# Performance work log

Hardware: AMD Instinct MI355X
Metric: run time of the kernel (lower is better)

## Reference

```python
"""Hybrid bidirectional encoder trunk: 2 layers of parallel head-group token mixing.

Each layer: adaLN-modulated RMSNorm -> ONE combined input projection whose columns are
partitioned among four mixers (Fourier / 2-D neighbourhood attention / bidirectional
retention / Conformer convolution), each with its own SiLU gate path -> concatenation
over head groups -> ONE output projection -> adaLN gate -> residual add. Final RMSNorm.

Inputs:  x (BATCH, SEQ, D_MODEL) float32, c (BATCH, D_MODEL) float32, plus per-layer
         parameters stacked along a leading DEPTH axis.
Output:  (BATCH, SEQ, D_MODEL)
"""
import jax, jax.numpy as jnp
from jax import lax

D_MODEL = 2048
BATCH = 2
SEQ = 4096
DEPTH = 2

GRID_W = 64
D_MIX = D_MODEL
N_MIXERS = 4
D_GROUP = D_MIX // N_MIXERS
HEAD_DIM = 64
N_NA_HEADS = D_GROUP // HEAD_DIM
N_RET_HEADS = D_GROUP // HEAD_DIM
N_FFT_GROUPS = 4
FFT_GROUP_DIM = D_GROUP // N_FFT_GROUPS
NA_KH_MAX = 8
NA_KW = 16
RET_CHUNK = 128
CONV_WIDTH = 31
ROPE_BASE = 10000.0
EPS = 1e-6
N_IN_PIECES = 13
D_IN = N_IN_PIECES * D_GROUP


def _rmsnorm(x, g):
    xf = x.astype(jnp.float32)
    ms = jnp.mean(xf * xf, axis=-1, keepdims=True)
    return (xf * lax.rsqrt(ms + EPS)).astype(x.dtype) * g


def _fourier_mix(u, w_fft):
    """FNet mixing: Re(2-D DFT over (positions, channels of each 128-wide group)), then linear map."""
    B, S, _ = u.shape
    uf = u.astype(jnp.float32).reshape(B, S, N_FFT_GROUPS, FFT_GROUP_DIM)
    y = jnp.real(jnp.fft.fft2(uf, axes=(1, 3), norm="ortho"))
    return y.reshape(B, S, D_GROUP).astype(u.dtype) @ w_fft


def _neighbourhood_attention(q, k, v, rel_bias):
    """2-D neighbourhood attention over the (ROWS, GRID_W) grid.
    q, k, v: (B, S, D_GROUP); rel_bias: (H, 2*NA_KH_MAX-1, 2*NA_KW-1).
    Key/value rows are gathered per query grid row; the column window is a band."""
    B, S, _ = q.shape
    rows = S // GRID_W
    kh = min(NA_KH_MAX, rows)

    def grid(t):
        return t.reshape(B, rows, GRID_W, N_NA_HEADS, HEAD_DIM)

    qg = grid(q) * (HEAD_DIM ** -0.5)
    kg, vg = grid(k), grid(v)
    r = jnp.arange(rows)
    row_start = jnp.clip(r - kh // 2, 0, rows - kh)
    key_rows = row_start[:, None] + jnp.arange(kh)[None, :]
    kb = kg[:, key_rows]
    vb = vg[:, key_rows]
    col = jnp.arange(GRID_W)
    col_start = jnp.clip(col - NA_KW // 2, 0, GRID_W - NA_KW)
    rel_c = col[None, :] - col_start[:, None]
    col_in = (rel_c >= 0) & (rel_c < NA_KW)
    dc = col[None, :] - col[:, None]
    dr = key_rows - r[:, None]
    bias = rel_bias[:, (dr + NA_KH_MAX - 1)[:, :, None, None],
                    jnp.clip(dc + NA_KW - 1, 0, 2 * NA_KW - 2)[None, None]]
    bias = bias.transpose(0, 1, 3, 2, 4)
    s = jnp.einsum('brqhd,brakhd->bhrqak', qg, kb).astype(jnp.float32)
    s = s + bias[None].astype(jnp.float32)
    s = jnp.where(col_in[:, None, :], s, -jnp.inf)
    p = jax.nn.softmax(s.reshape(B, N_NA_HEADS, rows, GRID_W, kh * GRID_W), axis=-1)
    p = p.reshape(B, N_NA_HEADS, rows, GRID_W, kh, GRID_W).astype(v.dtype)
    o = jnp.einsum('bhrqak,brakhd->brqhd', p, vb)
    return o.reshape(B, S, D_GROUP)


def _rotary(t):
    """Rotary relative-position rotation for retention q/k. t: (B, H, S, Dh) float32."""
    S = t.shape[2]
    half = HEAD_DIM // 2
    inv = ROPE_BASE ** (-jnp.arange(half, dtype=jnp.float32) / half)
    ang = jnp.arange(S, dtype=jnp.float32)[:, None] * inv[None, :]
    cos, sin = jnp.cos(ang), jnp.sin(ang)
    t1, t2 = t[..., :half], t[..., half:]
    return jnp.concatenate([t1 * cos - t2 * sin, t1 * sin + t2 * cos], axis=-1)


def _retention_direction(q, k, v, log_gamma, include_diag):
    """Chunkwise-recurrent retention in one direction. q,k,v: (B,H,S,Dh) f32; log_gamma: (H,)."""
    B, H, S, Dh = q.shape
    C = RET_CHUNK
    n = S // C
    qc = q.reshape(B, H, n, C, Dh)
    kc = k.reshape(B, H, n, C, Dh)
    vc = v.reshape(B, H, n, C, Dh)
    idx = jnp.arange(C, dtype=jnp.float32)
    diff = idx[:, None] - idx[None, :]
    mask = (diff >= 0) if include_diag else (diff > 0)
    lg = log_gamma[:, None, None]
    d_intra = jnp.where(mask, jnp.exp(lg * jnp.where(mask, diff, 0.0)), 0.0)
    scores = jnp.einsum('bhnid,bhnjd->bhnij', qc, kc) * d_intra[None, :, None]
    o_intra = jnp.einsum('bhnij,bhnjd->bhnid', scores, vc)
    k_decay = jnp.exp(log_gamma[:, None] * (C - 1 - idx)[None, :])
    kv = jnp.einsum('bhnjd,bhnje->nbhde', kc * k_decay[None, :, None, :, None], vc)
    chunk_decay = jnp.exp(log_gamma * C)[None, :, None, None]

    def step(state, kv_n):
        return chunk_decay * state + kv_n, state

    _, prev = lax.scan(step, jnp.zeros((B, H, Dh, Dh), jnp.float32), kv)
    q_decay = jnp.exp(log_gamma[:, None] * (idx + 1.0)[None, :])
    o_cross = jnp.einsum('bhnid,nbhde->bhnie', qc * q_decay[None, :, None, :, None], prev)
    return (o_intra + o_cross).reshape(B, H, S, Dh)


def _retention(q, k, v, logit_fwd, logit_bwd):
    """Bidirectional multi-scale retention: forward scan (incl. diagonal) + backward scan
    (strictly later positions) with separate decays, then per-head RMSNorm."""
    B, S, _ = q.shape

    def heads(t):
        return t.astype(jnp.float32).reshape(B, S, N_RET_HEADS, HEAD_DIM).transpose(0, 2, 1, 3)

    qh = _rotary(heads(q)) * (HEAD_DIM ** -0.5)
    kh = _rotary(heads(k))
    vh = heads(v)
    lf = jax.nn.log_sigmoid(logit_fwd.astype(jnp.float32))
    lb = jax.nn.log_sigmoid(logit_bwd.astype(jnp.float32))
    fwd = _retention_direction(qh, kh, vh, lf, True)
    bwd = _retention_direction(qh[:, :, ::-1], kh[:, :, ::-1], vh[:, :, ::-1], lb, False)[:, :, ::-1]
    o = fwd + bwd
    o = o * lax.rsqrt(jnp.mean(o * o, axis=-1, keepdims=True) + EPS)
    return o.transpose(0, 2, 1, 3).reshape(B, S, D_GROUP).astype(q.dtype)


def _conformer_conv(a, b, conv_w, conv_b, ln_g, ln_b, w_pw):
    """GLU -> centred depthwise conv (width 31) -> LayerNorm over channels -> swish -> pointwise."""
    u = a * jax.nn.sigmoid(b)
    y = lax.conv_general_dilated(
        u, conv_w[:, None, :].astype(u.dtype), window_strides=(1,),
        padding=[(CONV_WIDTH // 2, CONV_WIDTH // 2)],
        dimension_numbers=('NWC', 'WIO', 'NWC'), feature_group_count=D_GROUP) + conv_b
    yf = y.astype(jnp.float32)
    mu = jnp.mean(yf, axis=-1, keepdims=True)
    var = jnp.mean((yf - mu) ** 2, axis=-1, keepdims=True)
    y = ((yf - mu) * lax.rsqrt(var + EPS)).astype(u.dtype) * ln_g + ln_b
    return jax.nn.silu(y) @ w_pw


def setup_inputs(seed: int = 0) -> dict:
    key = jax.random.key(seed)
    ks = jax.random.split(key, 17)
    f32 = jnp.float32
    nrm = lambda k, shape, s: jax.random.normal(k, shape, f32) * s
    gam = 1.0 - 2.0 ** (-5.0 - jnp.arange(N_RET_HEADS, dtype=f32))
    ret_logit0 = jnp.log(gam) - jnp.log1p(-gam)
    return {
        "x": nrm(ks[0], (BATCH, SEQ, D_MODEL), 1.0),
        "c": nrm(ks[1], (BATCH, D_MODEL), 1.0),
        "norm_g": 1.0 + nrm(ks[2], (DEPTH, D_MODEL), 0.01),
        "w_ada": nrm(ks[3], (DEPTH, D_MODEL, 3 * D_MODEL), 0.5 * D_MODEL ** -0.5),
        "b_ada": nrm(ks[4], (DEPTH, 3 * D_MODEL), 0.01),
        "w_in": nrm(ks[5], (DEPTH, D_MODEL, D_IN), D_MODEL ** -0.5),
        "w_fft": nrm(ks[6], (DEPTH, D_GROUP, D_GROUP), D_GROUP ** -0.5),
        "na_rel_bias": nrm(ks[7], (DEPTH, N_NA_HEADS, 2 * NA_KH_MAX - 1, 2 * NA_KW - 1), 0.02),
        "ret_logit_fwd": ret_logit0[None] + nrm(ks[8], (DEPTH, N_RET_HEADS), 0.01),
        "ret_logit_bwd": ret_logit0[None] + nrm(ks[9], (DEPTH, N_RET_HEADS), 0.01),
        "conv_w": nrm(ks[10], (DEPTH, CONV_WIDTH, D_GROUP), CONV_WIDTH ** -0.5),
        "conv_b": nrm(ks[11], (DEPTH, D_GROUP), 0.01),
        "conv_ln_g": 1.0 + nrm(ks[12], (DEPTH, D_GROUP), 0.01),
        "conv_ln_b": nrm(ks[13], (DEPTH, D_GROUP), 0.01),
        "conv_w_pw": nrm(ks[14], (DEPTH, D_GROUP, D_GROUP), D_GROUP ** -0.5),
        "w_out": nrm(ks[15], (DEPTH, D_MIX, D_MODEL), D_MIX ** -0.5),
        "final_g": 1.0 + nrm(ks[16], (D_MODEL,), 0.01),
    }


def reference(x, c, norm_g, w_ada, b_ada, w_in, w_fft, na_rel_bias, ret_logit_fwd, ret_logit_bwd,
              conv_w, conv_b, conv_ln_g, conv_ln_b, conv_w_pw, w_out, final_g):
    c_act = jax.nn.silu(c)
    for l in range(DEPTH):
        mod = c_act @ w_ada[l] + b_ada[l]
        shift, scale, gate = jnp.split(mod, 3, axis=-1)
        h = _rmsnorm(x, norm_g[l]) * (1.0 + scale[:, None, :]) + shift[:, None, :]
        z = h @ w_in[l]
        (f_x, f_g, na_q, na_k, na_v, na_g, r_q, r_k, r_v, r_g,
         cv_a, cv_b, cv_g) = jnp.split(z, N_IN_PIECES, axis=-1)
        o_fft = _fourier_mix(f_x, w_fft[l]) * jax.nn.silu(f_g)
        o_na = _neighbourhood_attention(na_q, na_k, na_v, na_rel_bias[l]) * jax.nn.silu(na_g)
        o_ret = _retention(r_q, r_k, r_v, ret_logit_fwd[l], ret_logit_bwd[l]) * jax.nn.silu(r_g)
        o_cv = _conformer_conv(cv_a, cv_b, conv_w[l], conv_b[l], conv_ln_g[l], conv_ln_b[l],
                               conv_w_pw[l]) * jax.nn.silu(cv_g)
        y = jnp.concatenate([o_fft, o_na, o_ret, o_cv], axis=-1) @ w_out[l]
        x = x + gate[:, None, :] * y
    return _rmsnorm(x, final_g)
```

## Files before the change

kernel.hip:

```cpp
#include <hip/hip_runtime.h>
#include <hip/hip_cooperative_groups.h>
#include <cstdio>
#include <cstdint>
namespace cg = cooperative_groups;

#ifndef ONE_LAUNCH
#define ONE_LAUNCH 1
#endif

__device__ __forceinline__ int obid() { int b = (int)blockIdx.x; asm volatile("" : "+s"(b)); return b; }
__device__ __forceinline__ int otid() { int t; asm volatile("v_mov_b32 %0, %1" : "=v"(t) : "v"(threadIdx.x)); return t; }
namespace pg8 {
#define PG8_LAS __attribute__((address_space(3)))
typedef unsigned short bf16_t;
typedef short bf16x8 __attribute__((ext_vector_type(8)));
typedef float f32x4 __attribute__((ext_vector_type(4)));
typedef unsigned u32x4 __attribute__((ext_vector_type(4)));
constexpr int BM = 256, BK = 64, HALF = 128, HTB = HALF * BK * 2, STAGE_BYTES = 8 * HTB, NXCD = 8, WGM = 8;

__host__ __device__ __forceinline__ int lds_byte(int r, int c) { const int st = (r >> 4) * 2 + (c >> 5), rr = r & 15, cc = c & 31, ob = rr * 64 + cc * 2; return st * 1024 + (ob ^ (((ob >> 9) & 1) << 5)); }
__host__ __device__ __forceinline__ void stage_rc(int b, int& R, int& C) { const int st = b / 1024, sb = b % 1024, swz = sb ^ (((sb >> 9) & 1) << 5); R = (st >> 1) * 16 + swz / 64; C = (st & 1) * 32 + (swz % 64) / 2; }
__host__ __device__ __forceinline__ int perm32(int rho) { const int n = rho >> 4, i = rho & 15; return 8 * (i >> 2) + 4 * n + (i & 3); }

struct Unit { int pm, pn, aux, pad; const char* A; const char* B; };
// ... 85 lines not shown
        cur = nxt; cA = nA; cB = nB; ++ui;
        if constexpr (ALIGN_EPI) { if (wr == 1) PG8_BAR; }
    }
    PG8_WAIT_V(0);
    if constexpr (!ALIGN_EPI) { if (wr == 0) PG8_BAR; }
    PG8_BAR;
#undef PG8_SA
#undef PG8_SB
#undef PG8_STAGE
#undef PG8_LDA
#undef PG8_LDB
#undef PG8_MMA
#undef PG8_WAIT_V
#undef PG8_WAIT_L
#undef PG8_BAR
#undef PG8_SCHED
}
}

typedef unsigned short bf16;
typedef float f32x4 __attribute__((ext_vector_type(4)));
typedef unsigned u32x4 __attribute__((ext_vector_type(4)));
typedef unsigned u32x2 __attribute__((ext_vector_type(2)));
constexpr int NB = 2, SEQ = 4096, DM = 2048, MTOK = NB * SEQ, DIN = 6656, DG = 512, NL = 2;
constexpr int LDS_BYTES = 147456;
constexpr int NTHR = 512;

constexpr int WROWS = 7680;
constexpr size_t WS_WIN = 0;
constexpr size_t WS_WOUT = WS_WIN + (size_t)NL * WROWS * DM * 2;
constexpr size_t WS_WCS = WS_WOUT + (size_t)NL * DM * DM * 2;
constexpr size_t WS_WFXB = WS_WCS + (size_t)NL * 1024 * DG * 2;
constexpr size_t WS_WPW = WS_WFXB + (size_t)NL * DM * DG * 2;
constexpr size_t WS_DFT = WS_WPW + (size_t)NL * DG * DG * 2;
constexpr size_t WS_ROPE = WS_DFT + (size_t)SEQ * 2 * SEQ * 2;
constexpr size_t WS_MOD = WS_ROPE + (size_t)SEQ * 32 * 8;
constexpr size_t WS_U = WS_MOD + 131072;
constexpr size_t WS_PART = WS_U + (size_t)MTOK * DM * 2;
constexpr size_t WS_Z = WS_U + (size_t)4 * MTOK * DG * 4;
constexpr size_t WS_PQT = WS_Z + (size_t)MTOK * DIN * 2;
constexpr size_t WS_CVH = WS_PQT + (size_t)NB * DG * 2 * SEQ * 2;
constexpr size_t WS_CAT = WS_CVH + (size_t)MTOK * DG * 2;
constexpr size_t WS_KV = WS_CAT + (size_t)MTOK * DM * 2;
constexpr size_t WS_BAR = WS_KV + (size_t)2 * NB * 8 * 32 * 4096 * 4;
constexpr size_t WS_END = WS_BAR + 16384;

struct Params {
    const float* x; const float* c; const float* norm_g; const float* w_ada; const float* b_ada; const float* w_in; const float* w_fft; const float* na_bias;
    const float* rl_f; const float* rl_b; const float* conv_w; const float* conv_b; const float* ln_g; const float* ln_b; const float* w_pw; const float* w_out; const float* final_g;
    float* out; unsigned char* ws; int ph_lo, ph_hi;
};

#if defined(__HIP_DEVICE_COMPILE__)
typedef const __attribute__((address_space(4))) Params* KParams;
__device__ __forceinline__ KParams kparams() { KParams k = (KParams)__builtin_amdgcn_kernarg_segment_ptr(); asm volatile("" : "+s"(k)); return k; }
#else
typedef const Params* KParams;
__device__ __forceinline__ KParams kparams() { return nullptr; }
#endif
__device__ __forceinline__ unsigned f2bf(float f) { unsigned u = __float_as_uint(f); return (u + 0x7fffu + ((u >> 16) & 1u)) >> 16; }
__device__ __forceinline__ unsigned pk2(float lo, float hi) { return f2bf(lo) | (f2bf(hi) << 16); }
__device__ __forceinline__ float bf2f(bf16 b) { return __uint_as_float((unsigned)b << 16); }
__device__ __forceinline__ float bflo(unsigned u) { return __uint_as_float(u << 16); }
__device__ __forceinline__ float bfhi(unsigned u) { return __uint_as_float(u & 0xffff0000u); }
__device__ __forceinline__ float silu_f(float v) { return v / (1.f + __expf(-v)); }
__device__ __forceinline__ float wave_sum(float v) {
#pragma unroll
    for (int o = 1; o < 64; o <<= 1) v += __shfl_xor(v, o);
    return v;
}
__device__ __forceinline__ float wave_max(float v) {
#pragma unroll
    for (int o = 1; o < 64; o <<= 1) v = fmaxf(v, __shfl_xor(v, o));
    return v;
}

struct SchedS {
    pg8::StaticOrder o; const char* A; const char* B; size_t ta, tb;
    __device__ __forceinline__ bool next(int i, pg8::Unit& u) const { if (!o.next(i, u)) return false; u.A = A + (size_t)u.pm * ta; u.B = B + (size_t)u.pn * tb; u.aux = 0; return true; }
};
__device__ __forceinline__ SchedS make_sched(const void* A, int lda, const void* B, int ldb, int M, int N, int shift = 0) {
    SchedS s; s.o.init(M, N, (int)gridDim.x, (int)((obid() + gridDim.x - shift) % gridDim.x)); s.A = (const char*)A; s.B = (const char*)B; s.ta = (size_t)256 * lda * 2; s.tb = (size_t)256 * ldb * 2; return s;
}
struct SchedZ {
    pg8::StaticOrder o; const char* A; const char* B; int late;
    __device__ __forceinline__ bool next(int i, pg8::Unit& u) const { if (!o.next(i, u)) return false; const int jn = u.pn;
        u.pn = late ? (jn < 2 ? 2 + jn : 22 + jn) : (jn < 20 ? jn + 4 : jn + 6);
        u.A = A + (size_t)u.pm * (256 * DM * 2); u.B = B + (size_t)u.pn * (256 * DM * 2); u.aux = 0; return true; }
};
struct SchedDFT {
    const char* A; const char* B; int G, c;
    __device__ __forceinline__ bool next(int i, pg8::Unit& u) const {
        if (c < 0) return false;
        const int L = __builtin_amdgcn_readfirstlane(i * G + c); if (L >= 128) return false;
        const int sub = L >> 5, t = L & 31; u.pm = t >> 1; u.pn = t & 1; u.aux = sub;
        u.A = A + (size_t)((u.pm << 22) + ((sub & 1) << 13)); u.B = B + (size_t)(((sub >> 1) << 23) + (u.pn << 22) + ((sub & 1) << 13)); return true;
    }
};

struct EpiZ {
    static constexpr bool PERM = true;
    bf16* O; int ldc;
    __device__ __forceinline__ void operator()(const pg8::f32x4 (&acc)[2][2][4][2], const pg8::Unit& u, int wr, int wc, int fr, int fq) const {
        const int row0 = u.pm * 256 + wr * 64 + fr, col0 = u.pn * 256 + wc * 32 + 8 * fq;
#pragma unroll
        for (int ai = 0; ai < 2; ++ai)
#pragma unroll
            for (int m = 0; m < 4; ++m) { bf16* rowp = O + (size_t)(row0 + ai * 128 + m * 16) * ldc + col0;
#pragma unroll
                for (int bj = 0; bj < 2; ++bj) { const pg8::f32x4 v0 = acc[ai][bj][m][0], v1 = acc[ai][bj][m][1]; u32x4 w;
                    w.x = pg8::cvt_pk_bf16(v0[0], v0[1]); w.y = pg8::cvt_pk_bf16(v0[2], v0[3]); w.z = pg8::cvt_pk_bf16(v1[0], v1[1]); w.w = pg8::cvt_pk_bf16(v1[2], v1[3]);
                    *(u32x4*)(rowp + bj * 128) = w; } }
    }
};
struct EpiZ2 {
    static constexpr bool PERM = true;
    bf16* O; bf16* PQ;
    __device__ __forceinline__ void operator()(const pg8::f32x4 (&acc)[2][2][4][2], const pg8::Unit& u, int wr, int wc, int fr, int fq) const {
        const int row0 = u.pm * 256 + wr * 64 + fr;
        if (u.pn < 26) { const int col0 = u.pn * 256 + wc * 32 + 8 * fq;
#pragma unroll
            for (int ai = 0; ai < 2; ++ai)
#pragma unroll
                for (int m = 0; m < 4; ++m) { bf16* rowp = O + (size_t)(row0 + ai * 128 + m * 16) * DIN + col0;
#pragma unroll
                    for (int bj = 0; bj < 2; ++bj) { const pg8::f32x4 v0 = acc[ai][bj][m][0], v1 = acc[ai][bj][m][1]; u32x4 w;
                        w.x = pg8::cvt_pk_bf16(v0[0], v0[1]); w.y = pg8::cvt_pk_bf16(v0[2], v0[3]); w.z = pg8::cvt_pk_bf16(v1[0], v1[1]); w.w = pg8::cvt_pk_bf16(v1[2], v1[3]);
                        *(u32x4*)(rowp + bj * 128) = w; } }
        } else { const int np0 = (u.pn - 26) * 256 + wc * 32 + 8 * fq;
// ... 3 lines not shown
                for (int ai = 0; ai < 2; ++ai)
#pragma unroll
                    for (int m = 0; m < 4; ++m) { const int row = row0 + ai * 128 + m * 16, b = row >> 12, sq = row & 4095;
                        bf16* dst = PQ + ((size_t)(b * 512 + n) * 2 + pq) * 4096 + sq;
#pragma unroll
                        for (int nn = 0; nn < 2; ++nn)
#pragma unroll
                            for (int j = 0; j < 4; ++j) dst[(size_t)(4 * nn + j) * 8192] = (bf16)f2bf(acc[ai][bj][m][nn][j]); } }
        }
    }
};
struct EpiGate {
    static constexpr bool PERM = true;
    bf16* O; const bf16* Z; int coff, goff;
    __device__ __forceinline__ void operator()(const pg8::f32x4 (&acc)[2][2][4][2], const pg8::Unit& u, int wr, int wc, int fr, int fq) const {
        const int row0 = u.pm * 256 + wr * 64 + fr, col0 = u.pn * 256 + wc * 32 + 8 * fq;
#pragma unroll
        for (int ai = 0; ai < 2; ++ai)
#pragma unroll
            for (int m = 0; m < 4; ++m) { const size_t row = (size_t)(row0 + ai * 128 + m * 16);
#pragma unroll
                for (int bj = 0; bj < 2; ++bj) { const pg8::f32x4 v0 = acc[ai][bj][m][0], v1 = acc[ai][bj][m][1];
                    const u32x4 gz = *(const u32x4*)(Z + row * DIN + goff + col0 + bj * 128); u32x4 w;
                    w.x = pg8::cvt_pk_bf16(v0[0] * silu_f(bflo(gz.x)), v0[1] * silu_f(bfhi(gz.x))); w.y = pg8::cvt_pk_bf16(v0[2] * silu_f(bflo(gz.y)), v0[3] * silu_f(bfhi(gz.y)));
                    w.z = pg8::cvt_pk_bf16(v1[0] * silu_f(bflo(gz.z)), v1[1] * silu_f(bfhi(gz.z))); w.w = pg8::cvt_pk_bf16(v1[2] * silu_f(bflo(gz.w)), v1[3] * silu_f(bfhi(gz.w)));
                    *(u32x4*)(O + row * DM + coff + col0 + bj * 128) = w; } }
    }
};
struct EpiPart {
    static constexpr bool PERM = false;
    float* P;
    __device__ __forceinline__ void operator()(const pg8::f32x4 (&acc)[2][2][4][2], const pg8::Unit& u, int wr, int wc, int fr, int fq) const {
        const int row0 = u.pm * 256 + wr * 64 + fr, col0 = u.pn * 256 + wc * 32 + 4 * fq;
        float* base = P + (size_t)u.aux * 4096 * 512;
#pragma unroll
        for (int ai = 0; ai < 2; ++ai)
#pragma unroll
            for (int m = 0; m < 4; ++m) { float* rowp = base + (size_t)(row0 + ai * 128 + m * 16) * 512 + col0;
#pragma unroll
                for (int bj = 0; bj < 2; ++bj)
#pragma unroll
                    for (int n = 0; n < 2; ++n) *(pg8::f32x4*)(rowp + bj * 128 + n * 16) = acc[ai][bj][m][n]; }
    }
};
struct EpiRes {
    static constexpr bool PERM = false;
    const float* xin; float* xout; const float* gate;
    __device__ __forceinline__ void operator()(const pg8::f32x4 (&acc)[2][2][4][2], const pg8::Unit& u, int wr, int wc, int fr, int fq) const {
        const int row0 = u.pm * 256 + wr * 64 + fr, col0 = u.pn * 256 + wc * 32 + 4 * fq;
        const float* gp = gate + (size_t)(u.pm >> 4) * 6144 + col0;
        pg8::f32x4 gv[2][2];
#pragma unroll
        for (int bj = 0; bj < 2; ++bj)
#pragma unroll
            for (int n = 0; n < 2; ++n) gv[bj][n] = *(const pg8::f32x4*)(gp + bj * 128 + n * 16);
#pragma unroll
        for (int ai = 0; ai < 2; ++ai)
#pragma unroll
            for (int m = 0; m < 4; ++m) { const size_t ro = (size_t)(row0 + ai * 128 + m * 16) * DM + col0;
#pragma unroll
                for (int bj = 0; bj < 2; ++bj)
#pragma unroll
                    for (int n = 0; n < 2; ++n) { const pg8::f32x4 xi = *(const pg8::f32x4*)(xin + ro + bj * 128 + n * 16);
                        *(pg8::f32x4*)(xout + ro + bj * 128 + n * 16) = xi + gv[bj][n] * acc[ai][bj][m][n]; } }
    }
};

// ... 33 lines not shown
          cur = nxt; a0 = b0; a1 = b1; it = nit; } }
    { bf16* Wfx = (bf16*)(p.ws + WS_WFXB);
      for (int e = bid * NTHR + tid; e < NL * DM * DG / 8; e += G * NTHR) { const int l = e >> 17, r = e & 131071, k = r >> 6, c8 = (r & 63) * 8;
          const float* src = p.w_in + ((size_t)l * DM + k) * DIN + c8; const f32x4 a = *(const f32x4*)src, b4 = *(const f32x4*)(src + 4);
          u32x4 o; o.x = pk2(a[0], a[1]); o.y = pk2(a[2], a[3]); o.z = pk2(b4[0], b4[1]); o.w = pk2(b4[2], b4[3]);
          *(u32x4*)(Wfx + ((size_t)l * DM + k) * DG + c8) = o; } }
    { float* Wl = (float*)lds; float* tr = Wl + 128 * 65; bf16* Wcs = (bf16*)(p.ws + WS_WCS);
      for (int t2 = G - 1 - bid; t2 < 256; t2 += G) {
          const int t = t2 >> 1, ch = t2 & 1, l = t >> 6, pq = (t >> 5) & 1, g = (t >> 3) & 3, n0 = (t & 7) * 64;
#pragma unroll
          for (int i = 0; i < 4; ++i) { const int m = (tid >> 4) + 32 * i, nn = (tid & 15) * 4;
              const f32x4 v = *(const f32x4*)(p.w_fft + ((size_t)l * DG + g * 128 + m) * DG + n0 + nn);
              Wl[m * 65 + nn] = v[0]; Wl[m * 65 + nn + 1] = v[1]; Wl[m * 65 + nn + 2] = v[2]; Wl[m * 65 + nn + 3] = v[3]; }
          if (tid < 128) tr[tid] = pq ? sinpif((float)tid * (1.f / 64.f)) : cospif((float)tid * (1.f / 64.f));
          __syncthreads();
          const int nn = tid >> 3, cc = ch * 64 + (tid & 7) * 8; float acc[8];
#pragma unroll
          for (int i = 0; i < 8; ++i) acc[i] = 0.f;
#pragma unroll 4
          for (int m = 0; m < 128; ++m) { const float w = Wl[m * 65 + nn];
#pragma unroll
              for (int i = 0; i < 8; ++i) acc[i] += tr[((cc + i) * m) & 127] * w; }
          const float nrm = 0.0013810679320049757f;
          u32x4 o0;
          o0.x = pk2(acc[0] * nrm, acc[1] * nrm); o0.y = pk2(acc[2] * nrm, acc[3] * nrm); o0.z = pk2(acc[4] * nrm, acc[5] * nrm); o0.w = pk2(acc[6] * nrm, acc[7] * nrm);
          *(u32x4*)(Wcs + ((size_t)l * 1024 + pq * 512 + n0 + nn) * DG + g * 128 + cc) = o0;
          __syncthreads();
      } }
    __syncthreads();
    float* cosT = (float*)(lds + 32768); float* sinT = (float*)(lds + 49152); float* ca = (float*)(lds + 65536); float* red = (float*)(lds + 81920);
    for (int j = tid; j < 4096; j += NTHR) { cosT[j] = cospif((float)j * (1.f / 2048.f)); sinT[j] = sinpif((float)j * (1.f / 2048.f)); }
    for (int j = tid; j < 4096; j += NTHR) { const float cv = p.c[j]; ca[j] = cv / (1.f + expf(-cv)); }
    __syncthreads();
    bf16* DFT = (bf16*)(p.ws + WS_DFT);
    for (int k = bid; k < 4096; k += G) {
#pragma unroll
        for (int cc = 0; cc < 2; ++cc) { const int kk0 = (tid + cc * NTHR) * 8; float v[8];
#pragma unroll
            for (int j = 0; j < 8; ++j) { const int kk = kk0 + j, idx = (k * (kk & 4095)) & 4095; v[j] = (kk < 4096) ? cosT[idx] : -sinT[idx]; }
            u32x4 o; o.x = pk2(v[0], v[1]); o.y = pk2(v[2], v[3]); o.z = pk2(v[4], v[5]); o.w = pk2(v[6], v[7]);
            *(u32x4*)(DFT + (size_t)k * 8192 + kk0) = o; }
    }
    { float2* rope = (float2*)(p.ws + WS_ROPE);
      for (int e = bid * NTHR + tid; e < 4096 * 32; e += G * NTHR) { const int s = e >> 5, i = e & 31;
          const float inv = (float)pow(10000.0, -(double)i / 32.0); const float ang = (float)s * inv;
          double sn, cs; sincos((double)ang, &sn, &cs); rope[e] = make_float2((float)cs, (float)sn); } }
    float* mod = (float*)(p.ws + WS_MOD);
    for (int t = bid; t < 192; t += G) {
        const int l = t / 96, col = (t % 96) * 64 + lane; const float* W = p.w_ada + (size_t)l * DM * 6144 + col;
        float a0 = 0.f, a1 = 0.f;
        for (int k0 = wave * 256; k0 < wave * 256 + 256; k0 += 32) { float wv[32];
#pragma unroll
            for (int j = 0; j < 32; ++j) wv[j] = W[(size_t)(k0 + j) * 6144];
            asm volatile("" ::: "memory");
#pragma unroll
            for (int j = 0; j < 32; ++j) { a0 += ca[k0 + j] * wv[j]; a1 += ca[2048 + k0 + j] * wv[j]; } }
        red[(wave * 2 + 0) * 64 + lane] = a0; red[(wave * 2 + 1) * 64 + lane] = a1;
        __syncthreads();
        if (wave < 2) { float s = 0.f;
#pragma unroll
            for (int w = 0; w < 8; ++w) s += red[(w * 2 + wave) * 64 + lane];
            mod[(size_t)(l * 2 + wave) * 6144 + col] = s + p.b_ada[l * 6144 + col]; }
        __syncthreads();
    }
}

__device__ __forceinline__ void ph_norm(const Params& p_, int l) {
    const Params p = *kparams(); (void)p_;
    const int tid = otid(), lane = tid & 63, wave = tid >> 6;
    const float* xin = (l == 0) ? p.x : p.out; bf16* h = (bf16*)(p.ws + WS_U); const float* mod = (const float*)(p.ws + WS_MOD);
    for (int row = obid() * 8 + wave; row < MTOK; row += gridDim.x * 8) {
        const f32x4* xr = (const f32x4*)(xin + (size_t)row * DM) + lane; f32x4 v[8]; float ss = 0.f;
#pragma unroll
        for (int j = 0; j < 8; ++j) { v[j] = xr[64 * j]; ss += (v[j][0] * v[j][0] + v[j][1] * v[j][1]) + (v[j][2] * v[j][2] + v[j][3] * v[j][3]); }
        ss = wave_sum(ss); const float rstd = rsqrtf(ss * (1.f / DM) + 1e-6f);
// ... 293 lines not shown
      for (int it = 0; it < 6; ++it) { const int idx = tid + it * NTHR, tt = idx >> 6, cc = (idx & 63) * 8;
          if (idx < 46 * 64) { const u32x4 a = av[it], g = gv[it]; f32x4 u0, u1;
              u0[0] = bflo(a.x) / (1.f + __expf(-bflo(g.x))); u0[1] = bfhi(a.x) / (1.f + __expf(-bfhi(g.x))); u0[2] = bflo(a.y) / (1.f + __expf(-bflo(g.y))); u0[3] = bfhi(a.y) / (1.f + __expf(-bfhi(g.y)));
              u1[0] = bflo(a.z) / (1.f + __expf(-bflo(g.z))); u1[1] = bfhi(a.z) / (1.f + __expf(-bfhi(g.z))); u1[2] = bflo(a.w) / (1.f + __expf(-bflo(g.w))); u1[3] = bfhi(a.w) / (1.f + __expf(-bfhi(g.w)));
              *(f32x4*)(us + tt * 512 + cc) = u0; *(f32x4*)(us + tt * 512 + cc + 4) = u1; } } }
    float w[31];
#pragma unroll
    for (int k = 0; k < 31; ++k) w[k] = p.conv_w[(size_t)(l * 31 + k) * DG + tid];
    const float cb = p.conv_b[l * DG + tid];
    __syncthreads();
    for (int t = 0; t < 16; ++t) { float acc = cb;
#pragma unroll
        for (int k = 0; k < 31; ++k) acc += w[k] * us[(t + k) * 512 + tid];
        ys[t * 512 + tid] = acc; }
    __syncthreads();
#pragma unroll
    for (int tw = 0; tw < 2; ++tw) { const int t = wave + 8 * tw; float v[8]; float s = 0.f;
#pragma unroll
        for (int j = 0; j < 8; ++j) { v[j] = ys[t * 512 + lane + 64 * j]; s += v[j]; }
        const float mu = wave_sum(s) * (1.f / 512.f); float q = 0.f;
#pragma unroll
        for (int j = 0; j < 8; ++j) { v[j] -= mu; q += v[j] * v[j]; }
        const float rstd = rsqrtf(wave_sum(q) * (1.f / 512.f) + 1e-6f);
        bf16* orow = (bf16*)(p.ws + WS_CVH) + (size_t)(b * SEQ + t0 + t) * DG;
#pragma unroll
        for (int j = 0; j < 8; ++j) { const int ch = lane + 64 * j; const float y = v[j] * rstd * p.ln_g[l * DG + ch] + p.ln_b[l * DG + ch]; orow[ch] = (bf16)f2bf(silu_f(y)); } }
    __syncthreads();
}

__device__ __forceinline__ void ph_mixA(const Params& p, int l, unsigned char* lds) {
    const int G = gridDim.x, bid = obid();
    for (int t = bid; t < 512 * REP_R1; t += G) ret1_task(p, l, t & 511, lds);
    if (G == 256 && REP_NA == 1) {
        if (bid < 128) { for (int i = 0; i < 3; ++i) na2_task(p, l, 128 + bid * 3 + i, lds); }
        else na2_task(p, l, bid - 128, lds);
    } else for (int t = bid; t < 512 * REP_NA; t += G) na2_task(p, l, t & 511, lds);
    for (int t = bid; t < 512 * REP_CV; t += G) conv_task(p, l, t & 511, lds);
}

__device__ __forceinline__ void ph_combine(const Params& p_) {
    const Params p = *kparams(); (void)p_;
    const float* part = (const float*)(p.ws + WS_PART); bf16* CAT = (bf16*)(p.ws + WS_CAT); const bf16* Z = (const bf16*)(p.ws + WS_Z);
    for (int e = obid() * NTHR + otid(); e < MTOK * DG / 4; e += gridDim.x * NTHR) {
        const int row = e >> 7, c4 = (e & 127) * 4, b = row >> 12, k = row & 4095;
        f32x4 s = {0.f, 0.f, 0.f, 0.f};
#pragma unroll
        for (int ks = 0; ks < 2; ++ks) s += *(const f32x4*)(part + ((size_t)((b * 2 + ks) * 4096 + k)) * 512 + c4);
        const u32x2 gz = *(const u32x2*)(Z + (size_t)row * DIN + DG + c4);
        u32x2 w; w.x = pk2(s[0] * silu_f(bflo(gz.x)), s[1] * silu_f(bfhi(gz.x))); w.y = pk2(s[2] * silu_f(bflo(gz.y)), s[3] * silu_f(bfhi(gz.y)));
        *(u32x2*)(CAT + (size_t)row * DM + c4) = w;
    }
}

#define XB_TMO      128
#define XB_XCNT(j)  (256  + 64 * (j))
#define XB_XSUB(j)  (1280 + 64 * (j))
#define XB_XGEN(j)  (2304 + 64 * (j))
#define XB_TOP      3328
#define XB_TOPGEN   3392
#define XCD_BAR_WORDS 3456
#define XB_SPIN_CAP (1u << 20)
__device__ __forceinline__ unsigned xb_ld(unsigned* p)              { return __hip_atomic_load(p, __ATOMIC_RELAXED, __HIP_MEMORY_SCOPE_AGENT); }
__device__ __forceinline__ unsigned xb_add(unsigned* p, unsigned v) { return __hip_atomic_fetch_add(p, v, __ATOMIC_RELAXED, __HIP_MEMORY_SCOPE_AGENT); }
__device__ __forceinline__ unsigned xb_xcc_id() { return (unsigned)__builtin_amdgcn_s_getreg((3 << 11) | 20) & 0xFu; }
#define XB_SPIN(cond, bar) do { unsigned _sp = 0; while (cond) { __builtin_amdgcn_s_sleep(1); \
    if ((++_sp & 255u) == 0u) { if (xb_ld(&(bar)[XB_TMO])) break; if (_sp > XB_SPIN_CAP) { atomicAdd(&(bar)[XB_TMO], 1u); break; } } } } while (0)
struct XcdBarrier { unsigned* bar; unsigned x; volatile PG8_LAS unsigned* st; };
__device__ __forceinline__ XcdBarrier xcd_barrier_post(unsigned* bar, volatile PG8_LAS unsigned* st) {
    XcdBarrier b; b.bar = bar; b.x = xb_xcc_id(); b.st = st;
    if (otid() == 0) (void)xb_add(&bar[XB_XCNT(b.x)], 1u);
    return b;
}
__device__ __forceinline__ void xcd_barrier_complete(unsigned* bar, unsigned x, unsigned& nloc, unsigned& nx) {
    const unsigned G = gridDim.x * gridDim.y * gridDim.z;
    unsigned sum, cnt, mine, sp = 0u;
    for (;;) {
        sum = 0u; cnt = 0u; mine = 0u;
#pragma unroll
        for (unsigned j = 0; j < 16; ++j) { const unsigned c = xb_ld(&bar[XB_XCNT(j)]); sum += c; cnt += (c > 0u) ? 1u : 0u; mine = (j == x) ? c : mine; }
        if (sum == G) break;
// ... 1 lines not shown
        if ((++sp & 255u) == 0u) { if (xb_ld(&bar[XB_TMO])) break; if (sp > XB_SPIN_CAP) { atomicAdd(&bar[XB_TMO], 1u); break; } }
    }
    nloc = mine > 0u ? mine : 1u; nx = cnt > 0u ? cnt : 1u;
}
__device__ __forceinline__ void xcd_barrier(const XcdBarrier& b) {
    asm volatile("s_waitcnt vmcnt(0)" ::: "memory");
    __syncthreads();
    if (otid() == 0) {
        unsigned* bar = b.bar;
        __builtin_amdgcn_s_waitcnt(0);
        unsigned nloc = b.st[0], nx = b.st[1];
        if (nloc == 0u) { xcd_barrier_complete(bar, b.x, nloc, nx); b.st[0] = nloc; b.st[1] = nx; }
        const unsigned old = xb_add(&bar[XB_XSUB(b.x)], 1u);
        const unsigned gen = old / nloc;
        if (old + 1u == (gen + 1u) * nloc) {
            __builtin_amdgcn_fence(__ATOMIC_RELEASE, "agent");
            asm volatile("s_waitcnt vmcnt(0)" ::: "memory");
            const unsigned og = xb_add(&bar[XB_TOP], 1u);
            const unsigned tg = og / nx;
            if (og + 1u == (tg + 1u) * nx) xb_add(&bar[XB_TOPGEN], 1u);
            else XB_SPIN(xb_ld(&bar[XB_TOPGEN]) == tg, bar);
            __builtin_amdgcn_fence(__ATOMIC_ACQUIRE, "agent");
            xb_add(&bar[XB_XGEN(b.x)], 1u);
            asm volatile("s_waitcnt vmcnt(0)" ::: "memory");
        } else {
            XB_SPIN(xb_ld(&bar[XB_XGEN(b.x)]) == gen, bar);
            __builtin_amdgcn_fence(__ATOMIC_ACQUIRE, "agent");
            asm volatile("s_waitcnt vmcnt(0)" ::: "memory");
        }
    }
    __syncthreads();
}

constexpr int NPH = 12;
__global__ void __launch_bounds__(NTHR) mega(Params p) {
    extern __shared__ __attribute__((aligned(16))) unsigned char lds[];
    cg::grid_group grid = cg::this_grid();
    PG8_LAS unsigned char* ldsl = (PG8_LAS unsigned char*)lds;
    const int lo = p.ph_lo, hi = p.ph_hi;
#define IN(k) (lo <= (k) && (k) < hi)
#define SEAM(k) do { if (IN(k) && IN((k) + 1)) { xcd_barrier(xb); } } while (0)
    bf16* Zb = (bf16*)(kparams()->ws + WS_Z); bf16* CAT = (bf16*)(kparams()->ws + WS_CAT);
    volatile PG8_LAS unsigned* xst = (volatile PG8_LAS unsigned*)(ldsl + LDS_BYTES - 16);
    { const int t0_ = otid(); if (t0_ < 4) xst[t0_] = 0u; }
    __syncthreads();
    XcdBarrier xb = xcd_barrier_post((unsigned*)(kparams()->ws + WS_BAR), xst);
    if (p.ph_lo < 0) grid.sync();
    if (IN(0)) REPEAT(REP_PRO) { ph_prologue(p, lds); __syncthreads(); }
    SEAM(0);
    if (IN(0) && IN(1)) for (int r_ = 1; r_ < REP_SUB; ++r_) xcd_barrier(xb);
#pragma unroll
    for (int l = 0; l < NL; ++l) {
        const int pb = 1 + 5 * l;
        const char* Wl = (const char*)(kparams()->ws + WS_WIN + (size_t)l * WROWS * DM * 2);
        if (IN(pb)) {
            if (l == 0) {
#pragma unroll
                for (int ll = 0; ll < NL; ++ll) {
                    SchedS S = make_sched(kparams()->ws + WS_WCS + (size_t)ll * 1024 * DG * 2, DG, kparams()->ws + WS_WFXB + (size_t)ll * DM * DG * 2, DG, 1024, DM, 32 * ll);
                    EpiZ E{(bf16*)(kparams()->ws + WS_WIN + ((size_t)ll * WROWS + 6656) * DM * 2), DM};
                    pg8::gemm_phase<EpiZ, SchedS, true>(ldsl, pg8::Gemm{DG, DG, DG}, S, E);
                }
            }
            REPEAT(REP_NORM) ph_norm(p, l);
        }
        SEAM(pb);
        if (IN(pb + 1)) REPEAT(REP_Z) {
            SchedZ S; S.o.init(MTOK, 24 * 256, (int)gridDim.x, obid()); S.A = (const char*)(kparams()->ws + WS_U); S.B = Wl; S.late = 0;
            EpiZ2 E{Zb, (bf16*)(kparams()->ws + WS_PQT)};
            pg8::gemm_phase<EpiZ2, SchedZ, true>(ldsl, pg8::Gemm{DM, DM, DM}, S, E);
        }
        SEAM(pb + 1);
        if (IN(pb + 2)) {
            {
                SchedZ S; S.o.init(MTOK, 4 * 256, (int)gridDim.x, obid()); S.A = (const char*)(kparams()->ws + WS_U); S.B = Wl; S.late = 1;
                EpiZ2 E{Zb, (bf16*)(kparams()->ws + WS_PQT)};
                pg8::gemm_phase<EpiZ2, SchedZ, true>(ldsl, pg8::Gemm{DM, DM, DM}, S, E);
            }
            {
                const int G_ = (int)gridDim.x, b_ = obid(); const bool bal = (G_ == 256);
                SchedDFT S{(const char*)(kparams()->ws + WS_DFT), (const char*)(kparams()->ws + WS_PQT), bal ? 128 : G_, bal ? b_ - 128 : b_};
                EpiPart E{(float*)(kparams()->ws + WS_PART)};
                pg8::gemm_phase<EpiPart, SchedDFT, true>(ldsl, pg8::Gemm{8192, 8192, 4096}, S, E);
            }
            REPEAT(REP_MIX) ph_mixA(p, l, lds);
        }
        SEAM(pb + 2);
        if (IN(pb + 3)) REPEAT(REP_P3) {
            { SchedS S = make_sched(kparams()->ws + WS_CVH, DG, kparams()->ws + WS_WPW + (size_t)l * DG * DG * 2, DG, MTOK, DG);
              EpiGate E{CAT, Zb, 1536, 12 * DG};
              pg8::gemm_phase<EpiGate, SchedS, true>(ldsl, pg8::Gemm{DG, DG, DG}, S, E); }
            for (int t = obid(); t < 512 * REP_R2; t += gridDim.x) ret2_task(p, l, t & 511, lds);
            ph_combine(p);
        }
        SEAM(pb + 3);
        if (IN(pb + 4)) REPEAT(l == 0 ? REP_OUT : 1) {
            SchedS S = make_sched(CAT, DM, kparams()->ws + WS_WOUT + (size_t)l * DM * DM * 2, DM, MTOK, DM);
            EpiRes E{(l == 0) ? kparams()->x : kparams()->out, kparams()->out, (const float*)(kparams()->ws + WS_MOD) + (size_t)l * 2 * 6144 + 4096};
            pg8::gemm_phase<EpiRes, SchedS, true>(ldsl, pg8::Gemm{DM, DM, DM}, S, E);
        }
        SEAM(pb + 4);
    }
    if (IN(NPH - 1)) ph_final(p);
#undef IN
#undef SEAM
}

extern "C" void kernel_launch(void* const* d_in, const int* in_sizes, int n_in, void* d_out, int out_size, void* d_ws, size_t ws_size, hipStream_t stream) {
    static int grid_blocks = 0;
    if (grid_blocks == 0) {
        if (n_in != 17 || ws_size < WS_END) { fprintf(stderr, "kernel_launch: n_in %d ws %zu (need %zu)\n", n_in, ws_size, (size_t)WS_END); grid_blocks = -1; return; }
        int dev = 0, cus = 0, per_cu = 0;
        hipGetDevice(&dev); hipDeviceGetAttribute(&cus, hipDeviceAttributeMultiprocessorCount, dev);
        if (hipFuncSetAttribute((const void*)mega, hipFuncAttributeMaxDynamicSharedMemorySize, LDS_BYTES) != hipSuccess) { fprintf(stderr, "hipFuncSetAttribute failed\n"); grid_blocks = -1; return; }
        if (hipOccupancyMaxActiveBlocksPerMultiprocessor(&per_cu, (const void*)mega, NTHR, LDS_BYTES) != hipSuccess || per_cu < 1) { fprintf(stderr, "occupancy query: %d\n", per_cu); per_cu = 1; }
        (void)hipGetLastError();
        grid_blocks = cus * 1;
    }
    if (grid_blocks < 0) return;
    Params p{};
    p.x = (const float*)d_in[0]; p.c = (const float*)d_in[1]; p.norm_g = (const float*)d_in[2]; p.w_ada = (const float*)d_in[3]; p.b_ada = (const float*)d_in[4];
    p.w_in = (const float*)d_in[5]; p.w_fft = (const float*)d_in[6]; p.na_bias = (const float*)d_in[7]; p.rl_f = (const float*)d_in[8]; p.rl_b = (const float*)d_in[9];
    p.conv_w = (const float*)d_in[10]; p.conv_b = (const float*)d_in[11]; p.ln_g = (const float*)d_in[12]; p.ln_b = (const float*)d_in[13]; p.w_pw = (const float*)d_in[14];
    p.w_out = (const float*)d_in[15]; p.final_g = (const float*)d_in[16];
    p.out = (float*)d_out; p.ws = (unsigned char*)d_ws;
#if ONE_LAUNCH
    if (hipMemsetAsync((char*)d_ws + WS_BAR, 0, 16384, stream) != hipSuccess) { fprintf(stderr, "memset of the barrier words failed\n"); return; }
    p.ph_lo = 0; p.ph_hi = NPH;
    void* args[] = {&p};
    hipError_t e = hipLaunchCooperativeKernel((const void*)mega, dim3(grid_blocks), dim3(NTHR), args, LDS_BYTES, stream);
    if (e != hipSuccess) fprintf(stderr, "cooperative launch failed: %s (grid %d)\n", hipGetErrorString(e), grid_blocks);
#else
    for (int ph = 0; ph < NPH; ++ph) { p.ph_lo = ph; p.ph_hi = ph + 1; hipLaunchKernelGGL(mega, dim3(grid_blocks), dim3(NTHR), LDS_BYTES, stream, p); }
#endif
// ... 2 lines not shown
```

Before: 1.242 ms.

## Exploit DFT real-input symmetry to halve the sequence-DFT GEMM

Replaces the full 4096-point cos/sin DFT matrix GEMM with a folded form. The input is first combined with its mirror (s and N-s) into even/odd parts, which are then multiplied by half-size cosine (2305 rows) and sine (2047 rows) matrices. A combine phase reconstructs the full spectrum using the symmetry and adds the Nyquist term. The DFT GEMM also moves from the mixer phase into the conv-pointwise/retention phase with a rebalanced block split. The aim is roughly half the DFT FLOPs and a smaller DFT table. The cost is an extra fold pass, an additional grid-wide phase barrier per layer, and extra bf16 rounding from the folding step.

```diff
diff --git a/kernel.hip b/kernel.hip
--- a/kernel.hip
+++ b/kernel.hip
@@ -141,8 +141,10 @@
 constexpr size_t WS_WCS = WS_WOUT + (size_t)NL * DM * DM * 2;
 constexpr size_t WS_WFXB = WS_WCS + (size_t)NL * 1024 * DG * 2;
 constexpr size_t WS_WPW = WS_WFXB + (size_t)NL * DM * DG * 2;
-constexpr size_t WS_DFT = WS_WPW + (size_t)NL * DG * DG * 2;
-constexpr size_t WS_ROPE = WS_DFT + (size_t)SEQ * 2 * SEQ * 2;
+constexpr size_t WS_DC = WS_WPW + (size_t)NL * DG * DG * 2;
+constexpr size_t WS_DS = WS_DC + (size_t)2304 * 2048 * 2;
+constexpr size_t WS_PQF = WS_DS + (size_t)2048 * 2048 * 2;
+constexpr size_t WS_ROPE = WS_PQF + (size_t)NB * DG * 2 * 2048 * 2;
 constexpr size_t WS_MOD = WS_ROPE + (size_t)SEQ * 32 * 8;
 constexpr size_t WS_U = WS_MOD + 131072;
 constexpr size_t WS_PART = WS_U + (size_t)MTOK * DM * 2;
@@ -198,12 +200,13 @@
         u.A = A + (size_t)u.pm * (256 * DM * 2); u.B = B + (size_t)u.pn * (256 * DM * 2); u.aux = 0; return true; }
 };
 struct SchedDFT {
-    const char* A; const char* B; int G, c;
+    const char* DC; const char* DSn; const char* PQF; int G, c;
     __device__ __forceinline__ bool next(int i, pg8::Unit& u) const {
         if (c < 0) return false;
-        const int L = __builtin_amdgcn_readfirstlane(i * G + c); if (L >= 128) return false;
-        const int sub = L >> 5, t = L & 31; u.pm = t >> 1; u.pn = t & 1; u.aux = sub;
-        u.A = A + (size_t)((u.pm << 22) + ((sub & 1) << 13)); u.B = B + (size_t)(((sub >> 1) << 23) + (u.pn << 22) + ((sub & 1) << 13)); return true;
+        const int L = __builtin_amdgcn_readfirstlane(i * G + c); if (L >= 68) return false;
+        const int b = L / 34, t = L % 34, odd = (t >= 18) ? 1 : 0, tt = odd ? t - 18 : t; u.pm = tt >> 1; u.pn = tt & 1; u.aux = b * 2 + odd;
+        u.A = (odd ? DSn : DC) + (size_t)u.pm * (256 * 2048 * 2);
+        u.B = PQF + ((size_t)(b * 512 + u.pn * 256) * 4096 + odd * 2048) * 2; return true;
     }
 };
 
@@ -273,7 +276,7 @@
     float* P;
     __device__ __forceinline__ void operator()(const pg8::f32x4 (&acc)[2][2][4][2], const pg8::Unit& u, int wr, int wc, int fr, int fq) const {
         const int row0 = u.pm * 256 + wr * 64 + fr, col0 = u.pn * 256 + wc * 32 + 4 * fq;
-        float* base = P + (size_t)u.aux * 4096 * 512;
+        float* base = (u.aux & 1) ? P + (size_t)2 * 2304 * 512 + (size_t)(u.aux >> 1) * 2048 * 512 : P + (size_t)(u.aux >> 1) * 2304 * 512;
 #pragma unroll
         for (int ai = 0; ai < 2; ++ai)
 #pragma unroll
@@ -373,15 +376,12 @@
     for (int j = tid; j < 4096; j += NTHR) { cosT[j] = cospif((float)j * (1.f / 2048.f)); sinT[j] = sinpif((float)j * (1.f / 2048.f)); }
     for (int j = tid; j < 4096; j += NTHR) { const float cv = p.c[j]; ca[j] = cv / (1.f + expf(-cv)); }
     __syncthreads();
-    bf16* DFT = (bf16*)(p.ws + WS_DFT);
-    for (int k = bid; k < 4096; k += G) {
-#pragma unroll
-        for (int cc = 0; cc < 2; ++cc) { const int kk0 = (tid + cc * NTHR) * 8; float v[8];
-#pragma unroll
-            for (int j = 0; j < 8; ++j) { const int kk = kk0 + j, idx = (k * (kk & 4095)) & 4095; v[j] = (kk < 4096) ? cosT[idx] : -sinT[idx]; }
-            u32x4 o; o.x = pk2(v[0], v[1]); o.y = pk2(v[2], v[3]); o.z = pk2(v[4], v[5]); o.w = pk2(v[6], v[7]);
-            *(u32x4*)(DFT + (size_t)k * 8192 + kk0) = o; }
-    }
+    { bf16* DC = (bf16*)(p.ws + WS_DC); bf16* DSm = (bf16*)(p.ws + WS_DS);
+      for (int r = bid * 2 + (tid >> 8); r < 4352; r += G * 2) { const int is_sin = (r >= 2304) ? 1 : 0, k = is_sin ? r - 2304 : r, s0 = (tid & 255) * 8; float v[8];
+#pragma unroll
+          for (int j = 0; j < 8; ++j) { const int idx = (k * (s0 + j)) & 4095; v[j] = is_sin ? sinT[idx] : cosT[idx]; }
+          u32x4 o; o.x = pk2(v[0], v[1]); o.y = pk2(v[2], v[3]); o.z = pk2(v[4], v[5]); o.w = pk2(v[6], v[7]);
+          *(u32x4*)((is_sin ? DSm : DC) + (size_t)k * 2048 + s0) = o; } }
     { float2* rope = (float2*)(p.ws + WS_ROPE);
       for (int e = bid * NTHR + tid; e < 4096 * 32; e += G * NTHR) { const int s = e >> 5, i = e & 31;
           const float inv = (float)pow(10000.0, -(double)i / 32.0); const float ang = (float)s * inv;
@@ -741,20 +741,42 @@
     const int G = gridDim.x, bid = obid();
     for (int t = bid; t < 512 * REP_R1; t += G) ret1_task(p, l, t & 511, lds);
     if (G == 256 && REP_NA == 1) {
-        if (bid < 128) { for (int i = 0; i < 3; ++i) na2_task(p, l, 128 + bid * 3 + i, lds); }
-        else na2_task(p, l, bid - 128, lds);
+        if (bid < 128) na2_task(p, l, bid, lds);
+        else for (int i = 0; i < 3; ++i) na2_task(p, l, 128 + (bid - 128) * 3 + i, lds);
     } else for (int t = bid; t < 512 * REP_NA; t += G) na2_task(p, l, t & 511, lds);
     for (int t = bid; t < 512 * REP_CV; t += G) conv_task(p, l, t & 511, lds);
 }
 
+__device__ __forceinline__ void ph_fold(const Params& p_) {
+    const Params p = *kparams(); (void)p_;
+    const bf16* PQ = (const bf16*)(p.ws + WS_PQT); bf16* PQF = (bf16*)(p.ws + WS_PQF);
+    for (int e = obid() * NTHR + otid(); e < NB * DG * 2 * 256; e += gridDim.x * NTHR) {
+        const int row = e >> 8, s0 = (e & 255) * 8, pq = row & 1;
+        const bf16* src = PQ + (size_t)row * 4096;
+        const u32x4 own = *(const u32x4*)(src + s0), low = *(const u32x4*)(src + 4096 - s0 - 8);
+        const float top = (s0 == 0) ? 0.f : bf2f(src[4096 - s0]);
+        const float sg = pq ? -1.f : 1.f;
+        float o[8];
+        o[0] = bflo(own.x) + sg * top;            o[1] = bfhi(own.x) + sg * bfhi(low.w);
+        o[2] = bflo(own.y) + sg * bflo(low.w);    o[3] = bfhi(own.y) + sg * bfhi(low.z);
+        o[4] = bflo(own.z) + sg * bflo(low.z);    o[5] = bfhi(own.z) + sg * bfhi(low.y);
+        o[6] = bflo(own.w) + sg * bflo(low.y);    o[7] = bfhi(own.w) + sg * bfhi(low.x);
+        if (s0 == 0 && pq) o[0] = 0.f;
+        u32x4 w; w.x = pk2(o[0], o[1]); w.y = pk2(o[2], o[3]); w.z = pk2(o[4], o[5]); w.w = pk2(o[6], o[7]);
+        *(u32x4*)(PQF + (size_t)row * 2048 + s0) = w;
+    }
+}
 __device__ __forceinline__ void ph_combine(const Params& p_) {
     const Params p = *kparams(); (void)p_;
-    const float* part = (const float*)(p.ws + WS_PART); bf16* CAT = (bf16*)(p.ws + WS_CAT); const bf16* Z = (const bf16*)(p.ws + WS_Z);
+    const float* Ce = (const float*)(p.ws + WS_PART); const float* So = Ce + (size_t)2 * 2304 * 512;
+    bf16* CAT = (bf16*)(p.ws + WS_CAT); const bf16* Z = (const bf16*)(p.ws + WS_Z); const bf16* PQ = (const bf16*)(p.ws + WS_PQT);
     for (int e = obid() * NTHR + otid(); e < MTOK * DG / 4; e += gridDim.x * NTHR) {
-        const int row = e >> 7, c4 = (e & 127) * 4, b = row >> 12, k = row & 4095;
-        f32x4 s = {0.f, 0.f, 0.f, 0.f};
-#pragma unroll
-        for (int ks = 0; ks < 2; ++ks) s += *(const f32x4*)(part + ((size_t)((b * 2 + ks) * 4096 + k)) * 512 + c4);
+        const int row = e >> 7, c4 = (e & 127) * 4, b = row >> 12, k = row & 4095, kk = (k <= 2048) ? k : 4096 - k;
+        f32x4 s = *(const f32x4*)(Ce + ((size_t)b * 2304 + kk) * 512 + c4);
+        if (kk != 0 && kk != 2048) { const f32x4 so = *(const f32x4*)(So + ((size_t)b * 2048 + kk) * 512 + c4); s = (k <= 2048) ? s - so : s + so; }
+        const float alt = (k & 1) ? -1.f : 1.f;
+#pragma unroll
+        for (int j = 0; j < 4; ++j) s[j] += alt * bf2f(PQ[((size_t)(b * 512 + c4 + j) * 2) * 4096 + 2048]);
         const u32x2 gz = *(const u32x2*)(Z + (size_t)row * DIN + DG + c4);
         u32x2 w; w.x = pk2(s[0] * silu_f(bflo(gz.x)), s[1] * silu_f(bfhi(gz.x))); w.y = pk2(s[2] * silu_f(bflo(gz.y)), s[3] * silu_f(bfhi(gz.y)));
         *(u32x2*)(CAT + (size_t)row * DM + c4) = w;
@@ -822,7 +844,7 @@
     __syncthreads();
 }
 
-constexpr int NPH = 12;
+constexpr int NPH = 14;
 __global__ void __launch_bounds__(NTHR) mega(Params p) {
     extern __shared__ __attribute__((aligned(16))) unsigned char lds[];
     cg::grid_group grid = cg::this_grid();
@@ -841,7 +863,7 @@
     if (IN(0) && IN(1)) for (int r_ = 1; r_ < REP_SUB; ++r_) xcd_barrier(xb);
 #pragma unroll
     for (int l = 0; l < NL; ++l) {
-        const int pb = 1 + 5 * l;
+        const int pb = 1 + 6 * l;
         const char* Wl = (const char*)(kparams()->ws + WS_WIN + (size_t)l * WROWS * DM * 2);
         if (IN(pb)) {
             if (l == 0) {
@@ -867,29 +889,32 @@
                 EpiZ2 E{Zb, (bf16*)(kparams()->ws + WS_PQT)};
                 pg8::gemm_phase<EpiZ2, SchedZ, true>(ldsl, pg8::Gemm{DM, DM, DM}, S, E);
             }
-            {
-                const int G_ = (int)gridDim.x, b_ = obid(); const bool bal = (G_ == 256);
-                SchedDFT S{(const char*)(kparams()->ws + WS_DFT), (const char*)(kparams()->ws + WS_PQT), bal ? 128 : G_, bal ? b_ - 128 : b_};
-                EpiPart E{(float*)(kparams()->ws + WS_PART)};
-                pg8::gemm_phase<EpiPart, SchedDFT, true>(ldsl, pg8::Gemm{8192, 8192, 4096}, S, E);
-            }
             REPEAT(REP_MIX) ph_mixA(p, l, lds);
+            ph_fold(p);
         }
         SEAM(pb + 2);
         if (IN(pb + 3)) REPEAT(REP_P3) {
-            { SchedS S = make_sched(kparams()->ws + WS_CVH, DG, kparams()->ws + WS_WPW + (size_t)l * DG * DG * 2, DG, MTOK, DG);
-              EpiGate E{CAT, Zb, 1536, 12 * DG};
-              pg8::gemm_phase<EpiGate, SchedS, true>(ldsl, pg8::Gemm{DG, DG, DG}, S, E); }
-            for (int t = obid(); t < 512 * REP_R2; t += gridDim.x) ret2_task(p, l, t & 511, lds);
-            ph_combine(p);
+            const int G_ = (int)gridDim.x, b_ = obid(); const bool bal = (G_ == 256);
+            {
+                SchedDFT S{(const char*)(kparams()->ws + WS_DC), (const char*)(kparams()->ws + WS_DS), (const char*)(kparams()->ws + WS_PQF), G_, b_};
+                EpiPart E{(float*)(kparams()->ws + WS_PART)};
+                pg8::gemm_phase<EpiPart, SchedDFT, true>(ldsl, pg8::Gemm{2048, 4096, 2048}, S, E); }
+            {
+                SchedS S = make_sched(kparams()->ws + WS_CVH, DG, kparams()->ws + WS_WPW + (size_t)l * DG * DG * 2, DG, MTOK, DG, 68);
+                EpiGate E{CAT, Zb, 1536, 12 * DG};
+                pg8::gemm_phase<EpiGate, SchedS, true>(ldsl, pg8::Gemm{DG, DG, DG}, S, E); }
+            if (bal && REP_R2 == 1) { for (int t = b_ - 68; t >= 0 && t < 512; t += 188) ret2_task(p, l, t, lds); }
+            else for (int t = b_; t < 512 * REP_R2; t += G_) ret2_task(p, l, t & 511, lds);
         }
         SEAM(pb + 3);
-        if (IN(pb + 4)) REPEAT(l == 0 ? REP_OUT : 1) {
+        if (IN(pb + 4)) REPEAT(REP_CMB) ph_combine(p);
+        SEAM(pb + 4);
+        if (IN(pb + 5)) REPEAT(l == 0 ? REP_OUT : 1) {
             SchedS S = make_sched(CAT, DM, kparams()->ws + WS_WOUT + (size_t)l * DM * DM * 2, DM, MTOK, DM);
             EpiRes E{(l == 0) ? kparams()->x : kparams()->out, kparams()->out, (const float*)(kparams()->ws + WS_MOD) + (size_t)l * 2 * 6144 + 4096};
             pg8::gemm_phase<EpiRes, SchedS, true>(ldsl, pg8::Gemm{DM, DM, DM}, S, E);
         }
-        SEAM(pb + 4);
+        SEAM(pb + 5);
     }
     if (IN(NPH - 1)) ph_final(p);
 #undef IN
```

Result: faster. 1.165 ms (-6.3%).
